# Kernel tuning notes

Measured on AMD Instinct MI355X. Metric: run time of the kernel, lower is better.

Reference implementation:

```python
import jax, jax.numpy as jnp
from jax import lax
import numpy as np

D_MODEL = 2048
BATCH = 4
SEQ = 4096
DEPTH = 4

N_MIXERS = 2
D_FF = 5632
SWA_HEAD_DIM = 64
SWA_HEADS = D_MODEL // SWA_HEAD_DIM
SWA_KV_HEADS = SWA_HEADS // 8
SWA_WINDOW = 128
SWA_IN = (SWA_HEADS + 2 * SWA_KV_HEADS) * SWA_HEAD_DIM
NSA_HEAD_DIM = 128
NSA_HEADS = D_MODEL // NSA_HEAD_DIM
NSA_KV_HEADS = 4
CMP_BLOCK = 32
CMP_STRIDE = 16
CMP_HIDDEN = 2 * NSA_HEAD_DIM
SLC_BLOCK = 64
SLC_TOP_N = 16
NSA_WINDOW = 512
NSA_IN = NSA_HEADS * NSA_HEAD_DIM + 6 * NSA_KV_HEADS * NSA_HEAD_DIM + 3 * NSA_HEADS
ATTN_BLOCK = 128
SEL_CHUNK = 32
ROPE_THETA = 500000.0
ROPE_FRACTION = 4
NORM_EPS = 1e-6
NEG_INF = -1e30
FORCE_SCORE = 1e9
TINY = 1e-30
MAX_START_POS = 1024


def rms_norm(x, g):
    xf = x.astype(jnp.float32)
    y = xf * lax.rsqrt(jnp.mean(xf * xf, axis=-1, keepdims=True) + NORM_EPS)
    return (y * g).astype(x.dtype)


def partial_rope(x, pos):
    d = x.shape[-1]
    rd = d // ROPE_FRACTION
    half = rd // 2
    inv = 1.0 / (ROPE_THETA ** (jnp.arange(half, dtype=jnp.float32) * (2.0 / rd)))
    ang = pos.astype(jnp.float32)[..., None] * inv
    ang = ang.reshape(ang.shape[:2] + (1,) * (x.ndim - 3) + (half,))
    cos, sin = jnp.cos(ang), jnp.sin(ang)
    x1, x2, rest = x[..., :half], x[..., half:rd], x[..., rd:]
    rot = jnp.concatenate([x1 * cos - x2 * sin, x2 * cos + x1 * sin], axis=-1).astype(x.dtype)
    return jnp.concatenate([rot, rest], axis=-1)


def swiglu(x, w_in, w_out):
    gate, up = jnp.split(x @ w_in, 2, axis=-1)
    return (jax.nn.silu(gate) * up) @ w_out


def banded_attention(q, k, v, window, sinks=None):
    B, T, G, R, d = q.shape
    nb = T // ATTN_BLOCK
    P = window // ATTN_BLOCK
    qb = q.reshape(B, nb, ATTN_BLOCK, G, R, d)
    pad = ((0, 0), (P, 0), (0, 0), (0, 0), (0, 0))
    kb = jnp.pad(k.reshape(B, nb, ATTN_BLOCK, G, d), pad)
    vb = jnp.pad(v.reshape(B, nb, ATTN_BLOCK, G, d), pad)
    kw = jnp.concatenate([kb[:, s:s + nb] for s in range(P + 1)], axis=2)
    vw = jnp.concatenate([vb[:, s:s + nb] for s in range(P + 1)], axis=2)
    s = jnp.einsum('bnqgrd,bnkgd->bgrnqk', qb, kw).astype(jnp.float32) * (d ** -0.5)
    qi = jnp.arange(ATTN_BLOCK)[:, None]
    ki = jnp.arange((P + 1) * ATTN_BLOCK)[None, :]
    rel = qi + P * ATTN_BLOCK - ki
    kpos = jnp.arange(nb)[:, None, None] * ATTN_BLOCK - P * ATTN_BLOCK + ki
    mask = (rel >= 0) & (rel < window) & (kpos >= 0)
    s = jnp.where(mask, s, NEG_INF)
    if sinks is None:
        p = jax.nn.softmax(s, axis=-1)
    else:
        sink_col = jnp.broadcast_to(sinks.astype(jnp.float32)[:, :, None, None, None], s.shape[:-1] + (1,))
        p = jax.nn.softmax(jnp.concatenate([s, sink_col], axis=-1), axis=-1)[..., :-1]
    o = jnp.einsum('bgrnqk,bnkgd->bnqgrd', p.astype(v.dtype), vw)
    return o.reshape(B, T, G, R, d)


def swa_mixer(x, positions, w_in, q_norm, k_norm, sinks, w_out):
    B, T, _ = x.shape
    G, d = SWA_KV_HEADS, SWA_HEAD_DIM
    R = SWA_HEADS // G
    q, k, v = jnp.split(x @ w_in, [SWA_HEADS * d, (SWA_HEADS + G) * d], axis=-1)
    q = partial_rope(rms_norm(q.reshape(B, T, G, R, d), q_norm), positions)
    k = partial_rope(rms_norm(k.reshape(B, T, G, d), k_norm), positions)
    o = banded_attention(q, k, v.reshape(B, T, G, d), SWA_WINDOW, sinks.reshape(G, R))
    return o.reshape(B, T, SWA_HEADS * d) @ w_out


def compress(t, pe, w1, w2, idx):
    blocks = t[:, idx] + pe[:, None, :]
    hdn = jax.nn.silu(jnp.einsum('bnlgd,ldh->bngh', blocks, w1))
    return jnp.einsum('bngh,hd->bngd', hdn, w2)


def compressed_attention(q, k, v, positions, k_norm, pe_k, w1_k, w2_k, pe_v, w1_v, w2_v):
    B, T, G, R, d = q.shape
    n_cmp = (T - CMP_BLOCK) // CMP_STRIDE + 1
    starts = jnp.arange(n_cmp) * CMP_STRIDE
    idx = starts[:, None] + jnp.arange(CMP_BLOCK)[None, :]
    end_idx = starts + CMP_BLOCK - 1
    k_c = partial_rope(rms_norm(compress(k, pe_k, w1_k, w2_k, idx), k_norm), positions[:, end_idx])
    v_c = compress(v, pe_v, w1_v, w2_v, idx)
    s = jnp.einsum('btgrd,bngd->bgrtn', q, k_c).astype(jnp.float32) * (d ** -0.5)
    mask = end_idx[None, :] <= jnp.arange(T)[:, None]
    s = jnp.where(mask, s, NEG_INF)
    e = jnp.exp(s - jnp.max(s, axis=-1, keepdims=True)) * mask
    p = e / jnp.maximum(jnp.sum(e, axis=-1, keepdims=True), TINY)
    o = jnp.einsum('bgrtn,bngd->btgrd', p.astype(v.dtype), v_c)
    return o, p


def select_blocks(p_cmp, T):
    n_cmp = p_cmp.shape[-1]
    n_slc = T // SLC_BLOCK
    cs = jnp.arange(n_cmp)[:, None] * CMP_STRIDE
    ss = jnp.arange(n_slc)[None, :] * SLC_BLOCK
    overlap = ((cs < ss + SLC_BLOCK) & (cs + CMP_BLOCK > ss)).astype(jnp.float32)
    imp = jnp.einsum('bgrtn,nj->bgtj', p_cmp, overlap)
    t = jnp.arange(T)[:, None]
    j = jnp.arange(n_slc)[None, :]
    cur = t // SLC_BLOCK
    forced = (j == 0) | (j == cur) | (j == cur - 1)
    imp = jnp.where(forced, FORCE_SCORE, jnp.where(j * SLC_BLOCK <= t, imp, NEG_INF))
    _, idx = lax.top_k(imp, min(SLC_TOP_N, n_slc))
    return idx.transpose(0, 2, 1, 3)


def selected_attention(q, k, v, blk_idx):
    B, T, G, R, d = q.shape
    n_slc = T // SLC_BLOCK
    n_top = blk_idx.shape[-1]
    kb = k.reshape(B, n_slc, SLC_BLOCK, G, d).transpose(0, 3, 1, 2, 4)
    vb = v.reshape(B, n_slc, SLC_BLOCK, G, d).transpose(0, 3, 1, 2, 4)
    nc = T // SEL_CHUNK
    qc = q.reshape(B, nc, SEL_CHUNK, G, R, d).transpose(1, 0, 2, 3, 4, 5)
    ic = blk_idx.reshape(B, nc, SEL_CHUNK, G, n_top).transpose(1, 0, 2, 3, 4)
    tc = jnp.arange(T).reshape(nc, SEL_CHUNK)
    b_ix = jnp.arange(B)[:, None, None, None]
    g_ix = jnp.arange(G)[None, None, :, None]

    def chunk(args):
        q_, i_, t_ = args
        k_sel = kb[b_ix, g_ix, i_]
        v_sel = vb[b_ix, g_ix, i_]
        s = jnp.einsum('bcgrd,bcgnld->bcgrnl', q_, k_sel).astype(jnp.float32) * (d ** -0.5)
        kpos = i_[..., None] * SLC_BLOCK + jnp.arange(SLC_BLOCK)
        mask = (kpos <= t_[None, :, None, None, None])[:, :, :, None]
        s = jnp.where(mask, s, NEG_INF)
        p = jax.nn.softmax(s.reshape(s.shape[:4] + (n_top * SLC_BLOCK,)), axis=-1).reshape(s.shape)
        return jnp.einsum('bcgrnl,bcgnld->bcgrd', p.astype(v.dtype), v_sel)

    o = lax.map(chunk, (qc, ic, tc))
    return o.transpose(1, 0, 2, 3, 4, 5).reshape(B, T, G, R, d)


def nsa_mixer(x, positions, w_in, q_norm, k_norm, pe_k, w1_k, w2_k, pe_v, w1_v, w2_v, w_out):
    B, T, _ = x.shape
    H, G, d = NSA_HEADS, NSA_KV_HEADS, NSA_HEAD_DIM
    R = H // G
    splits = np.cumsum([H * d] + [G * d] * 6).tolist()
    q, kc, vc, ks, vs, kw, vw, gates = jnp.split(x @ w_in, splits, axis=-1)
    q = partial_rope(rms_norm(q.reshape(B, T, G, R, d), q_norm), positions)
    kc, vc, ks, vs, kw, vw = [t.reshape(B, T, G, d) for t in (kc, vc, ks, vs, kw, vw)]
    o_cmp, p_cmp = compressed_attention(q, kc, vc, positions, k_norm, pe_k, w1_k, w2_k, pe_v, w1_v, w2_v)
    ks = partial_rope(rms_norm(ks, k_norm), positions)
    o_slc = selected_attention(q, ks, vs, select_blocks(p_cmp, T))
    kw = partial_rope(rms_norm(kw, k_norm), positions)
    o_win = banded_attention(q, kw, vw, NSA_WINDOW)
    g = jax.nn.sigmoid(gates.reshape(B, T, 3, G, R))[..., None]
    o = g[:, :, 0] * o_cmp + g[:, :, 1] * o_slc + g[:, :, 2] * o_win
    return o.reshape(B, T, H * d) @ w_out


def setup_inputs(seed: int = 0) -> dict:
    key = jax.random.key(seed)
    k = jax.random.split(key, 24)
    n_swa = len(range(0, DEPTH, N_MIXERS))
    n_nsa = len(range(1, DEPTH, N_MIXERS))

    def dense(kk, shape, fan_in):
        return jax.random.normal(kk, shape, jnp.float32) * (fan_in ** -0.5)

    def gain(kk, shape):
        return 1.0 + 0.02 * jax.random.normal(kk, shape, jnp.float32)

    hd = NSA_HEAD_DIM
    x = jax.random.normal(k[0], (BATCH, SEQ, D_MODEL), jnp.float32)
    positions = (jax.random.randint(k[1], (BATCH, 1), 0, MAX_START_POS, dtype=jnp.int32)
                 + jnp.arange(SEQ, dtype=jnp.int32)[None, :])
    return {
        'x': x,
        'positions': positions,
        'ffn1_norm': gain(k[2], (DEPTH, D_MODEL)),
        'ffn1_w_in': dense(k[3], (DEPTH, D_MODEL, 2 * D_FF), D_MODEL),
        'ffn1_w_out': dense(k[4], (DEPTH, D_FF, D_MODEL), D_FF),
        'mix_norm': gain(k[5], (DEPTH, D_MODEL)),
        'ffn2_norm': gain(k[6], (DEPTH, D_MODEL)),
        'ffn2_w_in': dense(k[7], (DEPTH, D_MODEL, 2 * D_FF), D_MODEL),
        'ffn2_w_out': dense(k[8], (DEPTH, D_FF, D_MODEL), D_FF),
        'swa_w_in': dense(k[9], (n_swa, D_MODEL, SWA_IN), D_MODEL),
        'swa_q_norm': gain(k[10], (n_swa, SWA_HEAD_DIM)),
        'swa_k_norm': gain(k[11], (n_swa, SWA_HEAD_DIM)),
        'swa_sinks': jax.random.normal(k[12], (n_swa, SWA_HEADS), jnp.float32),
        'swa_w_out': dense(k[13], (n_swa, SWA_HEADS * SWA_HEAD_DIM, D_MODEL), SWA_HEADS * SWA_HEAD_DIM),
        'nsa_w_in': dense(k[14], (n_nsa, D_MODEL, NSA_IN), D_MODEL),
        'nsa_q_norm': gain(k[15], (n_nsa, hd)),
        'nsa_k_norm': gain(k[16], (n_nsa, hd)),
        'nsa_cmp_pe_k': 0.1 * jax.random.normal(k[17], (n_nsa, CMP_BLOCK, hd), jnp.float32),
        'nsa_cmp_w1_k': dense(k[18], (n_nsa, CMP_BLOCK, hd, CMP_HIDDEN), CMP_BLOCK * hd),
        'nsa_cmp_w2_k': dense(k[19], (n_nsa, CMP_HIDDEN, hd), CMP_HIDDEN),
        'nsa_cmp_pe_v': 0.1 * jax.random.normal(k[20], (n_nsa, CMP_BLOCK, hd), jnp.float32),
        'nsa_cmp_w1_v': dense(k[21], (n_nsa, CMP_BLOCK, hd, CMP_HIDDEN), CMP_BLOCK * hd),
        'nsa_cmp_w2_v': dense(k[22], (n_nsa, CMP_HIDDEN, hd), CMP_HIDDEN),
        'nsa_w_out': dense(k[23], (n_nsa, NSA_HEADS * hd, D_MODEL), NSA_HEADS * hd),
    }


def reference(x, positions, ffn1_norm, ffn1_w_in, ffn1_w_out, mix_norm, ffn2_norm, ffn2_w_in, ffn2_w_out,
              swa_w_in, swa_q_norm, swa_k_norm, swa_sinks, swa_w_out,
              nsa_w_in, nsa_q_norm, nsa_k_norm, nsa_cmp_pe_k, nsa_cmp_w1_k, nsa_cmp_w2_k,
              nsa_cmp_pe_v, nsa_cmp_w1_v, nsa_cmp_w2_v, nsa_w_out):
    h = x
    for i in range(DEPTH):
        h = h + 0.5 * swiglu(rms_norm(h, ffn1_norm[i]), ffn1_w_in[i], ffn1_w_out[i])
        hn = rms_norm(h, mix_norm[i])
        j = i // N_MIXERS
        if i % N_MIXERS == 0:
            h = h + swa_mixer(hn, positions, swa_w_in[j], swa_q_norm[j], swa_k_norm[j], swa_sinks[j], swa_w_out[j])
        else:
# ... rest of the reference not shown
```

## Files before the change

kernel.hip:

```cpp
#include <hip/hip_runtime.h>
#include <cstdio>
#include <cstdint>

#define DI __device__ __forceinline__
#define GAS __attribute__((address_space(1)))
#define LAS __attribute__((address_space(3)))

#ifndef RES_LO
#define RES_LO 0
#endif
#ifndef NSTAGES
#define NSTAGES 12
#endif

typedef unsigned short bf16_t;
typedef short bf16x8 __attribute__((ext_vector_type(8)));
typedef short s16x4 __attribute__((ext_vector_type(4)));
typedef float f32x4 __attribute__((ext_vector_type(4)));
typedef float f32x2 __attribute__((ext_vector_type(2)));
typedef float f32x16 __attribute__((ext_vector_type(16)));
typedef unsigned u32x4 __attribute__((ext_vector_type(4)));
typedef unsigned u32x2 __attribute__((ext_vector_type(2)));

constexpr int NB = 4, T = 4096, DM = 2048, M = NB * T, DFF = 5632, NFF = 2 * DFF, DEPTH = 4;
// ... 687 lines not shown
        for (int tk = gw; tk < 128; tk += NGW) { const int L2 = tk >> 6, kvi = (tk >> 5) & 1, l = tk & 31;
            const float* pe = (kvi ? arg_in<20>() : arg_in<17>()) + (size_t)L2 * 32 * 128 + l * 128;
            const float* w1 = (kvi ? arg_in<21>() : arg_in<18>()) + (size_t)L2 * 4096 * 256 + (size_t)l * 128 * 256;
            f32x4 acc = {0.f, 0.f, 0.f, 0.f};
            for (int d = 0; d < 128; ++d) { const float p = ((const GAS float*)pe)[d]; const f32x4 w = ((const GAS f32x4*)(w1 + (size_t)d * 256))[lane]; acc += w * p; }
            ((GAS f32x4*)(wsb + WS_BIASP + (size_t)(L2 * 2 + kvi) * SZ_BIASP + (size_t)l * 256 * 4))[lane] = acc;
        }
    }
    int off = gw;
    for (int jo = 0; jo < NJOBS_PRO; ++jo) {
        const int j = (int)JOB_ORDER[jo];
        TJob J; get_job(j, J);
        const int nitems = (J.K / 64) * (J.ndst / 64);
        int it = off;
        for (; it < nitems; it += NGW) transpose_item(J, scr, it, lane);
        off = it - nitems;
    }
}

DI void convert_deferred(LAS unsigned char* lds, int L2, int idx, int NIDLE, int wave, int lane) {
    LAS float* scr = (LAS float*)(lds + wave * 16640);
    const int gw = idx * NWAVES + wave, NGW = NIDLE * NWAVES;
    int off = gw;
#pragma unroll 1
    for (int q = 0; q < 2; ++q) {
        const int j = q == 0 ? 17 + 4 * L2 : 3 + 8 * L2;
        TJob J; get_job(j, J);
        const int nitems = (J.K / 64) * (J.ndst / 64);
        int it = off;
        for (; it < nitems; it += NGW) transpose_item(J, scr, it, lane);
        off = it - nitems;
    }
}

template <int CTRL> DI float dppf(float v) { return __builtin_bit_cast(float, __builtin_amdgcn_update_dpp(0, __builtin_bit_cast(int, v), CTRL, 0xF, 0xF, false)); }
template <int LPR> DI float row_sum(float ss) {
    ss += dppf<0xB1>(ss); ss += dppf<0x4E>(ss); ss += dppf<0x141>(ss);
    if constexpr (LPR == 16) ss += dppf<0x140>(ss);
    return ss;
}
template <int HD> DI void norm_rope8(float (&x)[8], const float* gain, const float* tab  , int sub) {
    constexpr int LPR = HD / 8, HALFR = HD / 8;
    float ss = 0.f;
#pragma unroll
    for (int e = 0; e < 8; ++e) ss += x[e] * x[e];
    if constexpr (HD == 64) ss = row_sum<LPR>(ss); else {
#pragma unroll
    for (int o = 1; o < LPR; o <<= 1) ss += __shfl_xor(ss, o); }
    const float rs = rsqrtf(ss * (1.0f / HD) + EPS);
#pragma unroll
    for (int e = 0; e < 8; ++e) x[e] = x[e] * rs * ((const GAS float*)gain)[sub * 8 + e];
    constexpr int XL = HALFR / 8;
    float y[8];
#pragma unroll
    for (int e = 0; e < 8; ++e) { if constexpr (HD == 64) y[e] = dppf<XL == 1 ? 0xB1 : 0x4E>(x[e]); else y[e] = __shfl_xor(x[e], XL); }
    if (sub < 2 * XL) {
        const bool first = sub < XL; const int i0 = (sub & (XL - 1)) * 8;
#pragma unroll
        for (int e = 0; e < 8; ++e) { const float cs = ((const GAS float*)tab)[i0 + e], sn = ((const GAS float*)tab)[HALFR + i0 + e];
            x[e] = first ? (x[e] * cs - y[e] * sn) : (x[e] * cs + y[e] * sn); }
    }
}
template <int D> DI void qnorm_rope(att::Core<D>& c, const float* gain, const float* tab, int hi) {
    constexpr int ND = D / 16, HALFR = D / 8;
    float x[ND][8]; float ss = 0.f;
#pragma unroll
    for (int d0 = 0; d0 < ND; ++d0) { const u32x4 w = __builtin_bit_cast(u32x4, c.qr[d0]);
        x[d0][0] = bflo(w.x); x[d0][1] = bfhi(w.x); x[d0][2] = bflo(w.y); x[d0][3] = bfhi(w.y); x[d0][4] = bflo(w.z); x[d0][5] = bfhi(w.z); x[d0][6] = bflo(w.w); x[d0][7] = bfhi(w.w);
#pragma unroll
        for (int e = 0; e < 8; ++e) ss += x[d0][e] * x[d0][e]; }
    ss = sum_xor32(ss);
    const float rs = __builtin_amdgcn_rsqf(ss * (1.0f / D) + EPS);
#pragma unroll
    for (int d0 = 0; d0 < ND; ++d0) { const f32x4 ga = *(const GAS f32x4*)(gain + d0 * 16 + hi * 8), gb = *(const GAS f32x4*)(gain + d0 * 16 + hi * 8 + 4);
#pragma unroll
        for (int e = 0; e < 8; ++e) x[d0][e] = x[d0][e] * rs * (e < 4 ? ga[e] : gb[e - 4]); }
    if constexpr (D == 64) {
        const f32x4 ca = *(const GAS f32x4*)(tab), cb = *(const GAS f32x4*)(tab + 4), sa = *(const GAS f32x4*)(tab + HALFR), sb = *(const GAS f32x4*)(tab + HALFR + 4);
#pragma unroll
        for (int e = 0; e < 8; ++e) { const float cs = e < 4 ? ca[e] : cb[e - 4], sn = e < 4 ? sa[e] : sb[e - 4];
            auto rr = __builtin_amdgcn_permlane32_swap(__float_as_uint(x[0][e]), __float_as_uint(x[0][e]), false, false);
            const float y = __uint_as_float(hi ? rr[0] : rr[1]);
            x[0][e] = hi ? (x[0][e] * cs + y * sn) : (x[0][e] * cs - y * sn); }
    } else {
        const f32x4 ca = *(const GAS f32x4*)(tab + hi * 8), cb = *(const GAS f32x4*)(tab + hi * 8 + 4), sa = *(const GAS f32x4*)(tab + HALFR + hi * 8), sb = *(const GAS f32x4*)(tab + HALFR + hi * 8 + 4);
#pragma unroll
        for (int e = 0; e < 8; ++e) { const float cs = e < 4 ? ca[e] : cb[e - 4], sn = e < 4 ? sa[e] : sb[e - 4];
            const float x1 = x[0][e], x2 = x[1][e]; x[0][e] = x1 * cs - x2 * sn; x[1][e] = x2 * cs + x1 * sn; }
    }
#pragma unroll
    for (int d0 = 0; d0 < ND; ++d0) { u32x4 w; w.x = cvtpk(x[d0][0], x[d0][1]); w.y = cvtpk(x[d0][2], x[d0][3]); w.z = cvtpk(x[d0][4], x[d0][5]); w.w = cvtpk(x[d0][6], x[d0][7]); c.qr[d0] = __builtin_bit_cast(bf16x8, w); }
}
struct KxNone { DI void apply(att::StgH<64>&, int, int) const {} DI void apply(att::StgH<128>&, int, int) const {} };
struct KxNorm64 { const float* gain; const float* tab;
    DI void apply(att::StgH<64>& s, int tile, int tid) const {
        const int sr = tid >> 3, sub = tid & 7; const u32x4 w = __builtin_bit_cast(u32x4, s.x[0]); float x[8];
        x[0] = bflo(w.x); x[1] = bfhi(w.x); x[2] = bflo(w.y); x[3] = bfhi(w.y); x[4] = bflo(w.z); x[5] = bfhi(w.z); x[6] = bflo(w.w); x[7] = bfhi(w.w);
        norm_rope8<64>(x, gain, tab + (size_t)(64 * tile + sr) * 16, sub);
        u32x4 o; o.x = cvtpk(x[0], x[1]); o.y = cvtpk(x[2], x[3]); o.z = cvtpk(x[4], x[5]); o.w = cvtpk(x[6], x[7]); s.x[0] = __builtin_bit_cast(bf16x8, o); }
    DI void apply(att::StgH<128>&, int, int) const {} };
DI void ld8(const bf16_t* p, float (&x)[8]) { const u32x4 w = *(const GAS u32x4*)p; x[0] = bflo(w.x); x[1] = bfhi(w.x); x[2] = bflo(w.y); x[3] = bfhi(w.y); x[4] = bflo(w.z); x[5] = bfhi(w.z); x[6] = bflo(w.w); x[7] = bfhi(w.w); }
DI void st8(bf16_t* p, const float (&x)[8]) { u32x4 w; w.x = cvtpk(x[0], x[1]); w.y = cvtpk(x[2], x[3]); w.z = cvtpk(x[4], x[5]); w.w = cvtpk(x[6], x[7]); *(GAS u32x4*)p = w; }

DI void nsa_normrope(int L2, int gw, int NGW, int lane) {
    unsigned char* const wsb = arg_ws();
    bf16_t* qkv = (bf16_t*)(wsb + WS_ACT); const float* tab = (const float*)(wsb + WS_ROPE128);
    const float* kg = arg_in<16>() + L2 * 128;
    const int grp = lane >> 4, sub = lane & 15;
    float gn[8];
#pragma unroll
    for (int e = 0; e < 8; ++e) gn[e] = ((const GAS float*)kg)[sub * 8 + e];
    const bool roper = sub < 4, first = sub < 2; const int i0 = (sub & 1) * 8;
    const long nrows = (long)M * 8, stride = (long)NGW * 4;
    for (long hr0 = (long)gw * 4 + grp; hr0 < nrows; hr0 += stride * 4) {
        u32x4 w[4]; f32x4 ca[4], cb[4], sa[4], sb[4]; bf16_t* p[4]; bool ok[4];
#pragma unroll
        for (int u = 0; u < 4; ++u) { const long hr = hr0 + u * stride; ok[u] = hr < nrows; const long hq = ok[u] ? hr : hr0;
            const int m = (int)(hq >> 3), j = (int)(hq & 7); const int col = j < 4 ? NS_KS + j * 128 : NS_KW + (j - 4) * 128;
            p[u] = qkv + (size_t)m * NS_N + col + sub * 8; w[u] = *(const GAS u32x4*)p[u];
            const float* t = tab + (size_t)m * 32 + i0;
            ca[u] = *(const GAS f32x4*)t; cb[u] = *(const GAS f32x4*)(t + 4); sa[u] = *(const GAS f32x4*)(t + 16); sb[u] = *(const GAS f32x4*)(t + 20); }
#pragma unroll
        for (int u = 0; u < 4; ++u) {
            float x[8]; x[0] = bflo(w[u].x); x[1] = bfhi(w[u].x); x[2] = bflo(w[u].y); x[3] = bfhi(w[u].y); x[4] = bflo(w[u].z); x[5] = bfhi(w[u].z); x[6] = bflo(w[u].w); x[7] = bfhi(w[u].w);
            float ss = 0.f;
#pragma unroll
            for (int e = 0; e < 8; ++e) ss += x[e] * x[e];
            ss = row_sum<16>(ss);
            const float rs = rsqrtf(ss * (1.0f / 128) + EPS);
#pragma unroll
            for (int e = 0; e < 8; ++e) x[e] = x[e] * rs * gn[e];
            float y[8];
#pragma unroll
            for (int e = 0; e < 8; ++e) y[e] = dppf<0x4E>(x[e]);
            if (roper) {
#pragma unroll
                for (int e = 0; e < 8; ++e) { const float cs = e < 4 ? ca[u][e] : cb[u][e - 4], sn = e < 4 ? sa[u][e] : sb[u][e - 4];
                    x[e] = first ? (x[e] * cs - y[e] * sn) : (x[e] * cs + y[e] * sn); }
            }
            if (ok[u]) st8(p[u], x);
        }
    }
}

struct SeqRange { int lo, hi; DI bool first(int& j) const { j = lo; return lo <= hi; } DI bool next(int j, int& jn) const { jn = j + 1; return jn <= hi; } };
struct MaskWin { int t, w, tmin, tmax;
    DI bool ok(int, int key) const { return key <= t && key > t - w; }
    DI bool partial(int j) const { return !(64 * j + 63 <= tmin && 64 * j > tmax - w); }
    DI bool rowok(int) const { return true; } };
DI void swa_attention(int L2, char* lds, int vcu, int G, int tid, int wave, int lane) {
#define SWA_QKV ((const bf16_t*)(arg_ws() + WS_ACT))
#define SWA_RTAB ((const float*)(arg_ws() + WS_ROPE64))
    const int r32 = lane & 31, hi = lane >> 5;
    float* ws = (float*)(lds + 32768) + wave * 64;
    bf16_t* stg = (bf16_t*)(lds + 32768 + 2048) + wave * 2048;
    constexpr int NU = NB * 4 * (T / 32);
    const int per = (NU + G - 1) / G;
    for (int ui = 0; ui < per; ++ui) {
        const int u = vcu * per + ui; if (u >= NU) break;
        const int bg = u / (T / 32), qt = u % (T / 32), b = bg >> 2, g = bg & 3;
        const int t0 = qt * 32, t = t0 + r32, h = 8 * g + wave;
        att::Core<64> c;
        att::load_q<64>(c, SWA_QKV + (size_t)(b * T + t) * SW_N + h * 64, hi);
        qnorm_rope<64>(c, arg_in<10>() + L2 * 64, SWA_RTAB + (size_t)(b * T + t) * 16, hi);
        const float sink = ((const GAS float*)(arg_in<12>() + L2 * 32))[h];
        att::core_reset<64>(c, sink * 8.0f, 1.0f);
        SeqRange seq; seq.lo = (t0 - 127) < 0 ? 0 : ((t0 - 127) >> 6); seq.hi = (t0 + 31) >> 6;
        MaskWin mk; mk.t = t; mk.w = 128; mk.tmin = t0; mk.tmax = t0 + 31;
        KxNorm64 kx; kx.gain = arg_in<11>() + L2 * 64; kx.tab = SWA_RTAB + (size_t)b * T * 16;
        att::run_tiles<64, true>(c, lds, ws, SWA_QKV + (size_t)b * T * SW_N + 2048 + g * 64, SWA_QKV + (size_t)b * T * SW_N + 2304 + g * 64, SW_N, seq, mk, kx, tid, lane);
        if (hi == 0) ws[r32] = fast_rcp(c.l_reg);
        LDS_WAIT();
#pragma unroll
        for (int r = 0; r < 16; ++r) { const int orow = att::crow(r, hi); const float f = ws[orow];
#pragma unroll
            for (int d0 = 0; d0 < 2; ++d0) stg[orow * 64 + d0 * 32 + r32] = f2bf1(c.o[d0][r] * f); }
        LDS_WAIT();
#pragma unroll
        for (int i = 0; i < 4; ++i) { const int row = i * 8 + (lane >> 3), ch = lane & 7; const u32x4 v = *(const u32x4*)(stg + row * 64 + ch * 8);
            *(GAS u32x4*)((bf16_t*)(arg_ws() + WS_OB) + (size_t)(b * T + t0 + row) * DM + h * 64 + ch * 8) = v; }
        LDS_WAIT();
    }
}

DI void nsa_compress(int L2, char* lds, int vcu, int G, int tid, int wave, int lane) {
    unsigned char* const wsb = arg_ws(); const float* const kgain = arg_in<16>() + L2 * 128;
    const bf16_t* qkv = (const bf16_t*)(wsb + WS_ACT);
    const int r32 = lane & 31, hi = lane >> 5;
    char* abuf = lds; bf16_t* hid = (bf16_t*)(lds + 65536); float* outf = (float*)(lds + 65536 + 17408);
    const int sn = tid >> 4, sc16 = tid & 15;
    for (int it = vcu; it < 256; it += G) {
        const int kvi = it >> 7, bg = (it >> 3) & 15, nt = it & 7, b = bg >> 2, g = bg & 3, n0 = nt * 32;
        const bf16_t* w1t = (const bf16_t*)(wsb + WS_W1 + (size_t)(L2 * 2 + kvi) * SZ_W1);
        const bf16_t* w2t = (const bf16_t*)(wsb + WS_W2 + (size_t)(L2 * 2 + kvi) * SZ_W2);
        const float* biasp = (const float*)(wsb + WS_BIASP + (size_t)(L2 * 2 + kvi) * SZ_BIASP);
        const int colb = (kvi ? NS_VC : NS_KC) + g * 128;
        f32x16 acc;
#pragma unroll
        for (int r = 0; r < 16; ++r) acc[r] = 0.f;
        const bf16_t* brow = w1t + ((size_t)wave * 256 * 64 + lane) * 8;
        bf16x8 areg[8];
#define CMP_ALOAD(ck) do { _Pragma("unroll") for (int i_ = 0; i_ < 8; ++i_) { int tok_ = 16 * (n0 + sn) + 8 * (ck) + i_; tok_ = tok_ > T - 1 ? T - 1 : tok_; \
            areg[i_] = *(const GAS bf16x8*)(qkv + (size_t)(b * T + tok_) * NS_N + colb + sc16 * 8); } } while (0)
#define CMP_BLOAD(dst, l2) do { _Pragma("unroll") for (int q_ = 0; q_ < 16; ++q_) dst[q_] = *(const GAS bf16x8*)(brow + (size_t)(16 * (l2) + q_) * 512); } while (0)
        CMP_ALOAD(0);
        bf16x8 bA[16], bB[16];
        CMP_BLOAD(bA, 0);
        __syncthreads();
        for (int ck = 0; ck < 4; ++ck) {
#pragma unroll
            for (int i = 0; i < 8; ++i) *(bf16x8*)(abuf + i * 8192 + att::koff<128>(sn, sc16 * 16)) = areg[i];
            __syncthreads();
            if (ck < 3) CMP_ALOAD(ck + 1);
#pragma unroll
            for (int p = 0; p < 4; ++p) {
                const int l2 = ck * 4 + p;
                if (p & 1) { if (l2 + 1 < 16) CMP_BLOAD(bA, l2 + 1); } else { CMP_BLOAD(bB, l2 + 1); }
#pragma unroll
                for (int q = 0; q < 16; ++q) {
                    const bf16x8 av = *(const bf16x8*)(abuf + (2 * p + (q >> 3)) * 8192 + att::koff<128>(r32, ((q & 7) * 16 + hi * 8) * 2));
                    acc = __builtin_amdgcn_mfma_f32_32x32x16_bf16(av, (p & 1) ? bB[q] : bA[q], acc, 0, 0, 0);
                }
            }
            __syncthreads();
        }
#undef CMP_ALOAD
#undef CMP_BLOAD
        float bias = 0.f;
        { float bl[32];
#pragma unroll
          for (int l = 0; l < 32; ++l) bl[l] = ((const GAS float*)biasp)[l * 256 + 32 * wave + r32];
#pragma unroll
          for (int l = 0; l < 32; ++l) bias += bl[l]; }
#pragma unroll
        for (int r = 0; r < 16; ++r) hid[att::crow(r, hi) * 264 + 32 * wave + r32] = f2bf1(silu(acc[r] + bias));
        __syncthreads();
        if (wave < 4) {
            f32x16 o2;
#pragma unroll
            for (int r = 0; r < 16; ++r) o2[r] = 0.f;
            const bf16_t* b2 = w2t + (size_t)(32 * wave + r32) * 256 + hi * 8;
#pragma unroll
            for (int k0 = 0; k0 < 16; ++k0) {
                const bf16x8 av = *(const bf16x8*)(hid + r32 * 264 + k0 * 16 + hi * 8);
                const bf16x8 bv = *(const GAS bf16x8*)(b2 + k0 * 16);
                o2 = __builtin_amdgcn_mfma_f32_32x32x16_bf16(av, bv, o2, 0, 0, 0);
            }
#pragma unroll
            for (int r = 0; r < 16; ++r) outf[att::crow(r, hi) * 132 + 32 * wave + r32] = o2[r];
        }
        __syncthreads();
        {
            const int grp = lane >> 4, sub = lane & 15, row = wave * 4 + grp, nn = n0 + row;
            float x[8];
#pragma unroll
            for (int e = 0; e < 8; ++e) x[e] = outf[row * 132 + sub * 8 + e];
            if (kvi == 0) {
                int tok = 16 * nn + 31; tok = tok > T - 1 ? T - 1 : tok;
                norm_rope8<128>(x, kgain, (const float*)(wsb + WS_ROPE128) + (size_t)(b * T + tok) * 32, sub);
            }
            bf16_t* dst = (bf16_t*)(wsb + (kvi ? WS_VC : WS_KC)) + ((size_t)(b * 256 + nn) * 4 + g) * 128 + sub * 8;
            st8(dst, x);
        }
    }
    __syncthreads();
}

DI void nsa_gates(int L2, char* lds, int vcu, int G, int wave, int lane) {
    unsigned char* const wsb = arg_ws();
    const int j16 = lane & 15, q4 = lane >> 4, kp = wave & 1, pr = wave >> 1;
    float* part = (float*)lds + (pr & 1) * (24 * 64);
    for (int base = 0; base < M / 32; base += 2 * G) {
        if (base == 0) {
            const int s0 = wave >= 4 ? (wave - 4) * 3 : 12 + wave, ns = wave >= 4 ? 3 : 1;
#pragma unroll 1
            for (int sl = 0; sl < ns; ++sl) nsa_normrope(L2, vcu * 16 + s0 + sl, G * 16, lane);
        }
        const int it = base + pr * G + vcu; const bool valid = wave < 4 && it < M / 32;
        const int row0 = it * 32;
        f32x4 c[2][3];
#pragma unroll
        for (int rb = 0; rb < 2; ++rb)
#pragma unroll
            for (int cb = 0; cb < 3; ++cb) c[rb][cb] = (f32x4){0.f, 0.f, 0.f, 0.f};
        if (valid) {
            const bf16_t* hb = (const bf16_t*)(wsb + WS_HB); const bf16_t* wg = (const bf16_t*)(wsb + WS_WG + (size_t)L2 * SZ_WG);
            const bf16_t* hp = hb + (size_t)(row0 + j16) * 256 + q4 * 8;
            const bf16_t* wp = wg + (size_t)j16 * DM + q4 * 8;
#pragma unroll 4
            for (int kk = 0; kk < DM / 64; ++kk) { const int ks = kp * (DM / 64) + kk;
                const bf16_t* hk = hp + (size_t)(ks >> 3) * ((size_t)M * 256) + (ks & 7) * 32;
                const bf16x8 h0 = *(const GAS bf16x8*)hk, h1 = *(const GAS bf16x8*)(hk + 16 * 256);
                const bf16x8 w0 = *(const GAS bf16x8*)(wp + ks * 32), w1 = *(const GAS bf16x8*)(wp + (size_t)16 * DM + ks * 32), w2 = *(const GAS bf16x8*)(wp + (size_t)32 * DM + ks * 32);
                c[0][0] = __builtin_amdgcn_mfma_f32_16x16x32_bf16(w0, h0, c[0][0], 0, 0, 0); c[0][1] = __builtin_amdgcn_mfma_f32_16x16x32_bf16(w1, h0, c[0][1], 0, 0, 0); c[0][2] = __builtin_amdgcn_mfma_f32_16x16x32_bf16(w2, h0, c[0][2], 0, 0, 0);
                c[1][0] = __builtin_amdgcn_mfma_f32_16x16x32_bf16(w0, h1, c[1][0], 0, 0, 0); c[1][1] = __builtin_amdgcn_mfma_f32_16x16x32_bf16(w1, h1, c[1][1], 0, 0, 0); c[1][2] = __builtin_amdgcn_mfma_f32_16x16x32_bf16(w2, h1, c[1][2], 0, 0, 0);
            }
            if (kp) {
#pragma unroll
                for (int rb = 0; rb < 2; ++rb)
#pragma unroll
                    for (int cb = 0; cb < 3; ++cb)
#pragma unroll
                        for (int e = 0; e < 4; ++e) part[((rb * 3 + cb) * 4 + e) * 64 + lane] = c[rb][cb][e];
            }
        }
        __syncthreads();
        if (valid && kp == 0) {
            const float* rowss = (const float*)(wsb + WS_ROWSS); float* gates = (float*)(wsb + WS_GATES);
#pragma unroll
            for (int rb = 0; rb < 2; ++rb) {
                float s = 0.f;
#pragma unroll
                for (int q = 0; q < 8; ++q) s += ((const GAS float*)rowss)[(size_t)(q4 * 8 + q) * M + row0 + rb * 16 + j16];
                s = sum_xor32(sum_xor16(s));
                const float rs = __builtin_amdgcn_rsqf(s * (1.0f / DM) + EPS);
#pragma unroll
                for (int cb = 0; cb < 3; ++cb) { f32x4 v;
#pragma unroll
                    for (int e = 0; e < 4; ++e) v[e] = (c[rb][cb][e] + part[((rb * 3 + cb) * 4 + e) * 64 + lane]) * rs;
                    *(GAS f32x4*)(gates + (size_t)(row0 + rb * 16 + j16) * 48 + cb * 16 + 4 * q4) = v; }
            }
        }
        __syncthreads();
    }
}

struct MaskCmp { int t; DI bool ok(int, int n) const { return 16 * n + 31 <= t; } DI bool partial(int) const { return true; } DI bool rowok(int) const { return true; } };
struct MaskSel { int t, qt; unsigned long long sel;
    DI bool ok(int, int key) const { return key <= t; }
    DI bool partial(int j) const { return j >= qt; }
    DI bool rowok(int j) const { return ((sel >> j) & 1ull) != 0ull; } };
struct SeqBits { unsigned long long bits; DI bool first(int& j) const { if (!bits) return false; j = __builtin_ctzll(bits); return true; }
    DI bool next(int j, int& jn) const { const unsigned long long rest = j >= 63 ? 0ull : (bits >> (j + 1)); if (!rest) return false; jn = j + 1 + __builtin_ctzll(rest); return true; } };
constexpr int NSL_KV = 0, NSL_OST = 65536, NSL_IMP = 135168, NSL_WS = 151552, NSL_SEL = 153600;
static_assert(NSL_OST + 8 * 32 * 136 * 2 <= NSL_IMP && NSL_IMP + 8 * 2048 <= NSL_WS && NSL_SEL + 512 <= MISC_OFF, "nsa LDS map");
DI void nsa_stage_out(att::Core<128>& c, bf16_t* stg, float* ws, float fac, bool first, int r32, int hi) {
    if (hi == 0) ws[r32] = fac;
    LDS_WAIT();
#pragma unroll
    for (int r = 0; r < 16; ++r) { const int orow = att::crow(r, hi); const float f = ws[orow];
#pragma unroll
        for (int d0 = 0; d0 < 4; ++d0) { bf16_t* p = stg + orow * 136 + d0 * 32 + r32; float v = c.o[d0][r] * f; if (!first) v += bf2f(*p); *p = f2bf1(v); } }
    LDS_WAIT();
}
DI void nsa_attention(int L2, char* lds, int vcu, int G, int tid, int wave, int lane) {
#define NSA_QKV ((const bf16_t*)(arg_ws() + WS_ACT))
#define NSA_KC ((const bf16_t*)(arg_ws() + WS_KC))
#define NSA_VC ((const bf16_t*)(arg_ws() + WS_VC))
    const int r32 = lane & 31, hi = lane >> 5, tl = r32 >> 2, r = r32 & 3;
    float* ws = (float*)(lds + NSL_WS) + wave * 64;
    bf16_t* stg = (bf16_t*)(lds + NSL_OST) + wave * (32 * 136);
    float* imp = (float*)(lds + NSL_IMP) + wave * 512;
    unsigned long long* selm = (unsigned long long*)(lds + NSL_SEL);
    constexpr float C = 0.088388347648318440f * 1.4426950408889634f;
    const int nper = (G == 256) ? 4 : (1024 + G - 1) / G;
    for (int ui = 0; ui < nper; ++ui) {
        int bg, qt;
        if (G == 256) { const int s = vcu & 15; bg = vcu >> 4; qt = ui == 0 ? s : (ui == 1 ? 31 - s : (ui == 2 ? 32 + s : 63 - s)); }
        else { const int u = ui * G + vcu; if (u >= 1024) break; bg = u >> 6; qt = u & 63; }
        const int b = bg >> 2, g = bg & 3, t0 = qt * 64, t = t0 + 8 * wave + tl, h = 4 * g + r;
        const bf16_t* rowp = NSA_QKV + (size_t)(b * T + t) * NS_N;
        att::Core<128> c;
        att::load_q<128>(c, rowp + h * 128, hi);
        qnorm_rope<128>(c, arg_in<15>() + L2 * 128, (const float*)(arg_ws() + WS_ROPE128) + (size_t)(b * T + t) * 32, hi);
#define NSA_GATE(k_) sigmoidf_(((const GAS float*)(arg_ws() + WS_GATES))[(size_t)(b * T + t) * 48 + h + 16 * (k_)])
        const int ncmp_tiles = (4 * qt + 3 + 63) >> 6;
        {
            att::core_reset<128>(c, att::M_INIT, 0.f);
            SeqRange seq; seq.lo = 0; seq.hi = ncmp_tiles - 1;
            MaskCmp mk; mk.t = t;
            att::run_tiles<128, false>(c, lds + NSL_KV, ws, NSA_KC + (size_t)b * 256 * 512 + g * 128, NSA_VC + (size_t)b * 256 * 512 + g * 128, 512, seq, mk, KxNone(), tid, lane);
            const bool has = (t >= 31) && c.l_reg > 0.f;
            nsa_stage_out(c, stg, ws, has ? NSA_GATE(0) * fast_rcp(c.l_reg) : 0.f, true, r32, hi);
        }
        unsigned long long mysel, usel;
        if (qt < 16) { mysel = (2ull << qt) - 1ull; usel = mysel; }
        else {
            const float inv_l = (c.l_reg > 0.f) ? fast_rcp(c.l_reg) : 0.f, mC = -c.m_reg * C;
            float carry = 0.f;
            for (int j = 0; j < ncmp_tiles; ++j) {
                att::StgH<128> s; att::stg_ld<128>(s, NSA_KC + (size_t)(b * 256 + 64 * j) * 512 + g * 128, 512, tid);
                __syncthreads();
                att::stg_wrK<128>(s, lds + NSL_KV, tid);
                __syncthreads();
                f32x16 p0, p1; att::qkt<128>(p0, p1, lds + NSL_KV, c.qr, r32, hi);
#pragma unroll
                for (int q = 0; q < 16; ++q) { const int n = 64 * j + att::crow(q, hi);
                    p0[q] = (16 * n + 31 <= t) ? fast_exp2(fmaf(p0[q], C, mC)) * inv_l : 0.f;
                    p1[q] = (16 * (n + 32) + 31 <= t) ? fast_exp2(fmaf(p1[q], C, mC)) * inv_l : 0.f; }
                float own0[4], own1[4], pl0[4], pl1[4];
#pragma unroll
                for (int q = 0; q < 4; ++q) { own0[q] = (p0[4 * q] + p0[4 * q + 1]) + (p0[4 * q + 2] + p0[4 * q + 3]); own1[q] = (p1[4 * q] + p1[4 * q + 1]) + (p1[4 * q + 2] + p1[4 * q + 3]);
                    pl0[q] = __shfl_xor(p0[4 * q + 3], 32); pl1[q] = __shfl_xor(p1[4 * q + 3], 32); }
                if (hi == 1) {
#pragma unroll
                    for (int q = 0; q < 4; ++q) { own0[q] += pl0[q]; own1[q] += pl1[q]; }
                } else {
                    own0[0] += carry; own1[0] += pl0[3];
#pragma unroll
                    for (int q = 1; q < 4; ++q) { own0[q] += pl0[q - 1]; own1[q] += pl1[q - 1]; }
                    carry = pl1[3];
                }
#pragma unroll
                for (int q = 0; q < 4; ++q) { own0[q] += __shfl_xor(own0[q], 1); own0[q] += __shfl_xor(own0[q], 2); own1[q] += __shfl_xor(own1[q], 1); own1[q] += __shfl_xor(own1[q], 2); }
                if (r == 0) {
#pragma unroll
                    for (int q = 0; q < 4; ++q) { imp[tl * 64 + 16 * j + 2 * q + hi] = own0[q]; imp[tl * 64 + 16 * j + 8 + 2 * q + hi] = own1[q]; }
                }
            }
            LDS_WAIT();
            const int tk = lane >> 3, sub = lane & 7;
            float v[8]; int cnt[8];
#pragma unroll
            for (int e = 0; e < 8; ++e) { v[e] = imp[tk * 64 + 8 * e + sub]; cnt[e] = 0; }
            for (int J2 = 1; J2 <= qt - 2; ++J2) { const float x = imp[tk * 64 + J2];
#pragma unroll
                for (int e = 0; e < 8; ++e) { const int J = 8 * e + sub; cnt[e] += (x > v[e] || (x == v[e] && J2 < J)) ? 1 : 0; } }
            unsigned long long m64 = 0ull;
#pragma unroll
            for (int e = 0; e < 8; ++e) { const int J = 8 * e + sub;
                const bool sel = (J == 0) || (J == qt) || (J == qt - 1) || (J >= 1 && J <= qt - 2 && cnt[e] < 13);
                const unsigned long long bal = __ballot(sel);
                m64 |= ((bal >> (8 * tk)) & 0xffull) << (8 * e); }
            if (sub == 0) selm[wave * 8 + tk] = m64;
            __syncthreads();
            mysel = selm[wave * 8 + tl];
            unsigned long long uu = selm[lane];
#pragma unroll
            for (int o = 1; o < 64; o <<= 1) { const unsigned lo_ = __shfl_xor((unsigned)uu, o), hi_ = __shfl_xor((unsigned)(uu >> 32), o); uu |= ((unsigned long long)hi_ << 32) | lo_; }
            usel = ((unsigned long long)__builtin_amdgcn_readfirstlane((unsigned)(uu >> 32)) << 32) | (unsigned)__builtin_amdgcn_readfirstlane((unsigned)uu);
        }
        {
            att::core_reset<128>(c, att::M_INIT, 0.f);
            SeqBits seq; seq.bits = usel;
            MaskSel mk; mk.t = t; mk.qt = qt; mk.sel = mysel;
            att::run_tiles<128, false>(c, lds + NSL_KV, ws, NSA_QKV + (size_t)b * T * NS_N + NS_KS + g * 128, NSA_QKV + (size_t)b * T * NS_N + NS_VS + g * 128, NS_N, seq, mk, KxNone(), tid, lane);
            nsa_stage_out(c, stg, ws, NSA_GATE(1) * fast_rcp(c.l_reg), false, r32, hi);
        }
        {
            att::core_reset<128>(c, att::M_INIT, 0.f);
            SeqRange seq; seq.lo = qt - 8 < 0 ? 0 : qt - 8; seq.hi = qt;
            MaskWin mk; mk.t = t; mk.w = 512; mk.tmin = t0; mk.tmax = t0 + 63;
            att::run_tiles<128, false>(c, lds + NSL_KV, ws, NSA_QKV + (size_t)b * T * NS_N + NS_KW + g * 128, NSA_QKV + (size_t)b * T * NS_N + NS_VW + g * 128, NS_N, seq, mk, KxNone(), tid, lane);
            nsa_stage_out(c, stg, ws, NSA_GATE(2) * fast_rcp(c.l_reg), false, r32, hi);
        }
#pragma unroll
        for (int i = 0; i < 8; ++i) { const int row = i * 4 + (lane >> 4), ch = lane & 15; const u32x4 v = *(const u32x4*)(stg + row * 136 + ch * 8);
            *(GAS u32x4*)((bf16_t*)(arg_ws() + WS_OB) + (size_t)(b * T + t0 + 8 * wave + (row >> 2)) * DM + (4 * g + (row & 3)) * 128 + ch * 8) = v; }
        LDS_WAIT();
        __syncthreads();
    }
}

#define GRID_BAR() do { XcdBarrier bar_; bar_.bar = (unsigned*)(arg_ws() + WS_CTL) + CW_BAR; bar_.x = xb_xcc_id(); bar_.st = (volatile LAS unsigned*)((LAS unsigned char*)lds + MISC_OFF) + 8; xcd_barrier(bar_, wave_s == 0 && lane_id_v() == 0); } while (0)
#define LIGHT_BAR() do { XcdBarrier bar_; bar_.bar = (unsigned*)(arg_ws() + WS_CTL) + CW_BAR; bar_.x = xb_xcc_id(); bar_.st = (volatile LAS unsigned*)((LAS unsigned char*)lds + MISC_OFF) + 8; if (((volatile LAS unsigned*)((LAS unsigned char*)lds + MISC_OFF))[12]) xcd_barrier_local(bar_, wave_s == 0 && lane_id_v() == 0); else xcd_barrier(bar_, wave_s == 0 && lane_id_v() == 0); } while (0)
__global__ void __launch_bounds__(NWAVES * 64, 2) fwd_kernel(Args args) {
    extern __shared__ __attribute__((aligned(16))) unsigned char lds[];
    LAS unsigned char* ldsl = (LAS unsigned char*)lds;
    const int wave_s = __builtin_amdgcn_readfirstlane((int)threadIdx.x >> 6);
    {
        const int tid = threadIdx.x;
        volatile LAS unsigned* MISC = (volatile LAS unsigned*)(ldsl + MISC_OFF);
        for (int u = tid; u < (LDS_BYTES - MISC_OFF) / 4; u += NWAVES * 64) MISC[u] = 0u;
        __syncthreads();
        (void)xcd_barrier_post((unsigned*)(arg_ws() + WS_CTL) + CW_BAR, MISC + 8);
        { int bxs = blockIdx.x; asm volatile("" : "+s"(bxs)); if (tid == 0) __hip_atomic_store((unsigned*)(arg_ws() + WS_CTL + 8192) + bxs, xb_xcc_id() + 1u, __ATOMIC_RELAXED, __HIP_MEMORY_SCOPE_AGENT); }
    }
#define TIDV int tid_ = wave_s * 64 + lane_id_v(); asm volatile("" : "+v"(tid_)); int G_ = gridDim.x, bx_ = blockIdx.x; asm volatile("" : "+s"(G_), "+s"(bx_)); const int tid = tid_, lane = tid & 63, wave = __builtin_amdgcn_readfirstlane(tid >> 6); const int G = G_, bx = bx_, vcu = (G % 8 == 0) ? (bx % 8) * (G / 8) + bx / 8 : bx; (void)tid; (void)lane; (void)wave; (void)vcu
#ifndef NO_PRO
    { TIDV; prologue(ldsl, vcu, G, wave, lane); }
#endif
    GRID_BAR();
    {
        unsigned* xt = (unsigned*)(arg_ws() + WS_CTL + 8192);
// ... 115 lines not shown
```

Measured before the change: 10.37 ms.

## Share SWA K/V tiles across 64-query units with double-buffered LDS; retile NSA gates

The sliding-window attention now processes 64-query units. It stages up to three normalized K tiles and their V tiles into double-buffered LDS, with the next unit's K prefetched into registers, and reuses them for both 32-query halves. This removes redundant K/V loads and K norm/rope work that were repeated per 32-query tile. The NSA gate projection switches from 16x16x32 MFMAs to 32x32x16 MFMAs, computing 64 gate columns (48 used), and moves the norm/rope work onto idle waves. The costs are wasted gate columns, higher LDS footprint and register pressure, and an extra block barrier.

```diff
diff --git a/kernel.hip b/kernel.hip
--- a/kernel.hip
+++ b/kernel.hip
@@ -863,35 +863,65 @@
 #define SWA_QKV ((const bf16_t*)(arg_ws() + WS_ACT))
 #define SWA_RTAB ((const float*)(arg_ws() + WS_ROPE64))
     const int r32 = lane & 31, hi = lane >> 5;
-    float* ws = (float*)(lds + 32768) + wave * 64;
-    bf16_t* stg = (bf16_t*)(lds + 32768 + 2048) + wave * 2048;
-    constexpr int NU = NB * 4 * (T / 32);
+    constexpr int KB = 8192, BUFB = 49152;
+    float* ws = (float*)(lds + 98304) + wave * 64;
+    bf16_t* stg = (bf16_t*)(lds + 98304 + 2048) + wave * 2048;
+    constexpr int NU = NB * 4 * (T / 64);
     const int per = (NU + G - 1) / G;
+    att::StgH<64> sk0, sk1, sk2;
+#define SWA_TILES_LD(u_) do { const int bg_ = (u_) / (T / 64), q_ = (u_) % (T / 64), jl_ = q_ - 2 < 0 ? 0 : q_ - 2, n_ = q_ - jl_ + 1; \
+        const bf16_t* Kg_ = SWA_QKV + (size_t)(bg_ >> 2) * T * SW_N + 2048 + (bg_ & 3) * 64 + (size_t)64 * jl_ * SW_N; \
+        att::stg_ld<64>(sk0, Kg_, SW_N, tid); \
+        if (n_ > 1) att::stg_ld<64>(sk1, Kg_ + (size_t)64 * SW_N, SW_N, tid); \
+        if (n_ > 2) att::stg_ld<64>(sk2, Kg_ + (size_t)128 * SW_N, SW_N, tid); } while (0)
+    if (vcu * per < NU) SWA_TILES_LD(vcu * per);
     for (int ui = 0; ui < per; ++ui) {
         const int u = vcu * per + ui; if (u >= NU) break;
-        const int bg = u / (T / 32), qt = u % (T / 32), b = bg >> 2, g = bg & 3;
-        const int t0 = qt * 32, t = t0 + r32, h = 8 * g + wave;
-        att::Core<64> c;
-        att::load_q<64>(c, SWA_QKV + (size_t)(b * T + t) * SW_N + h * 64, hi);
-        qnorm_rope<64>(c, arg_in<10>() + L2 * 64, SWA_RTAB + (size_t)(b * T + t) * 16, hi);
+        const int bg = u / (T / 64), q64 = u % (T / 64), b = bg >> 2, g = bg & 3;
+        const int t0 = q64 * 64, h = 8 * g + wave, jlo = q64 - 2 < 0 ? 0 : q64 - 2, ntl = q64 - jlo + 1;
+        char* const Kl = lds + (ui & 1) * BUFB; char* const Vl = Kl + 3 * KB;
+        {
+            KxNorm64 kx; kx.gain = arg_in<11>() + L2 * 64; kx.tab = SWA_RTAB + (size_t)b * T * 16;
+            att::StgH<64> sv0, sv1, sv2;
+            const bf16_t* Vg = SWA_QKV + (size_t)b * T * SW_N + 2304 + g * 64 + (size_t)64 * jlo * SW_N;
+            att::stg_ld<64>(sv0, Vg, SW_N, tid); if (ntl > 1) att::stg_ld<64>(sv1, Vg + (size_t)64 * SW_N, SW_N, tid); if (ntl > 2) att::stg_ld<64>(sv2, Vg + (size_t)128 * SW_N, SW_N, tid);
+            kx.apply(sk0, jlo, tid); att::stg_wrK<64>(sk0, Kl, tid);
+            if (ntl > 1) { kx.apply(sk1, jlo + 1, tid); att::stg_wrK<64>(sk1, Kl + KB, tid); }
+            if (ntl > 2) { kx.apply(sk2, jlo + 2, tid); att::stg_wrK<64>(sk2, Kl + 2 * KB, tid); }
+            att::stg_wrV<64>(sv0, Vl, tid); if (ntl > 1) att::stg_wrV<64>(sv1, Vl + KB, tid); if (ntl > 2) att::stg_wrV<64>(sv2, Vl + 2 * KB, tid);
+        }
+        __syncthreads();
+        if (ui + 1 < per && u + 1 < NU) SWA_TILES_LD(u + 1);
+        const int vb0 = (int)(uintptr_t)Vl + att::v_rd_base(lane);
         const float sink = ((const GAS float*)(arg_in<12>() + L2 * 32))[h];
-        att::core_reset<64>(c, sink * 8.0f, 1.0f);
-        SeqRange seq; seq.lo = (t0 - 127) < 0 ? 0 : ((t0 - 127) >> 6); seq.hi = (t0 + 31) >> 6;
-        MaskWin mk; mk.t = t; mk.w = 128; mk.tmin = t0; mk.tmax = t0 + 31;
-        KxNorm64 kx; kx.gain = arg_in<11>() + L2 * 64; kx.tab = SWA_RTAB + (size_t)b * T * 16;
-        att::run_tiles<64, true>(c, lds, ws, SWA_QKV + (size_t)b * T * SW_N + 2048 + g * 64, SWA_QKV + (size_t)b * T * SW_N + 2304 + g * 64, SW_N, seq, mk, kx, tid, lane);
-        if (hi == 0) ws[r32] = fast_rcp(c.l_reg);
-        LDS_WAIT();
-#pragma unroll
-        for (int r = 0; r < 16; ++r) { const int orow = att::crow(r, hi); const float f = ws[orow];
-#pragma unroll
-            for (int d0 = 0; d0 < 2; ++d0) stg[orow * 64 + d0 * 32 + r32] = f2bf1(c.o[d0][r] * f); }
-        LDS_WAIT();
-#pragma unroll
-        for (int i = 0; i < 4; ++i) { const int row = i * 8 + (lane >> 3), ch = lane & 7; const u32x4 v = *(const u32x4*)(stg + row * 64 + ch * 8);
-            *(GAS u32x4*)((bf16_t*)(arg_ws() + WS_OB) + (size_t)(b * T + t0 + row) * DM + h * 64 + ch * 8) = v; }
-        LDS_WAIT();
-    }
+#pragma unroll 1
+        for (int hb = 0; hb < 2; ++hb) {
+            const int tq0 = t0 + 32 * hb, t = tq0 + r32;
+            att::Core<64> c;
+            att::load_q<64>(c, SWA_QKV + (size_t)(b * T + t) * SW_N + h * 64, hi);
+            qnorm_rope<64>(c, arg_in<10>() + L2 * 64, SWA_RTAB + (size_t)(b * T + t) * 16, hi);
+            att::core_reset<64>(c, sink * 8.0f, 1.0f);
+            MaskWin mk; mk.t = t; mk.w = 128; mk.tmin = tq0; mk.tmax = tq0 + 31;
+#pragma unroll 1
+            for (int sl = 0; sl < ntl; ++sl) {
+                f32x16 p0, p1; att::qkt<64>(p0, p1, Kl + sl * KB, c.qr, r32, hi);
+                att::tile_finish<64>(c, p0, p1, jlo + sl, mk, ws, vb0 + sl * KB, r32, hi);
+            }
+            if (hi == 0) ws[r32] = fast_rcp(c.l_reg);
+            LDS_WAIT();
+#pragma unroll
+            for (int r = 0; r < 16; ++r) { const int orow = att::crow(r, hi); const float f = ws[orow];
+#pragma unroll
+                for (int d0 = 0; d0 < 2; ++d0) stg[orow * 64 + d0 * 32 + r32] = f2bf1(c.o[d0][r] * f); }
+            LDS_WAIT();
+#pragma unroll
+            for (int i = 0; i < 4; ++i) { const int row = i * 8 + (lane >> 3), ch = lane & 7; const u32x4 v = *(const u32x4*)(stg + row * 64 + ch * 8);
+                *(GAS u32x4*)((bf16_t*)(arg_ws() + WS_OB) + (size_t)(b * T + tq0 + row) * DM + h * 64 + ch * 8) = v; }
+            LDS_WAIT();
+        }
+    }
+#undef SWA_TILES_LD
+    __syncthreads();
 }
 
 DI void nsa_compress(int L2, char* lds, int vcu, int G, int tid, int wave, int lane) {
@@ -979,58 +1009,42 @@
 
 DI void nsa_gates(int L2, char* lds, int vcu, int G, int wave, int lane) {
     unsigned char* const wsb = arg_ws();
-    const int j16 = lane & 15, q4 = lane >> 4, kp = wave & 1, pr = wave >> 1;
-    float* part = (float*)lds + (pr & 1) * (24 * 64);
+    const int r32 = lane & 31, hi = lane >> 5, kp = wave & 1, pr = wave >> 1;
+    float* part = (float*)lds + (pr & 1) * (32 * 64);
     for (int base = 0; base < M / 32; base += 2 * G) {
-        if (base == 0) {
-            const int s0 = wave >= 4 ? (wave - 4) * 3 : 12 + wave, ns = wave >= 4 ? 3 : 1;
-#pragma unroll 1
-            for (int sl = 0; sl < ns; ++sl) nsa_normrope(L2, vcu * 16 + s0 + sl, G * 16, lane);
-        }
         const int it = base + pr * G + vcu; const bool valid = wave < 4 && it < M / 32;
         const int row0 = it * 32;
-        f32x4 c[2][3];
-#pragma unroll
-        for (int rb = 0; rb < 2; ++rb)
-#pragma unroll
-            for (int cb = 0; cb < 3; ++cb) c[rb][cb] = (f32x4){0.f, 0.f, 0.f, 0.f};
+        f32x16 a0, a1;
+#pragma unroll
+        for (int r = 0; r < 16; ++r) { a0[r] = 0.f; a1[r] = 0.f; }
         if (valid) {
             const bf16_t* hb = (const bf16_t*)(wsb + WS_HB); const bf16_t* wg = (const bf16_t*)(wsb + WS_WG + (size_t)L2 * SZ_WG);
-            const bf16_t* hp = hb + (size_t)(row0 + j16) * 256 + q4 * 8;
-            const bf16_t* wp = wg + (size_t)j16 * DM + q4 * 8;
-#pragma unroll 4
-            for (int kk = 0; kk < DM / 64; ++kk) { const int ks = kp * (DM / 64) + kk;
-                const bf16_t* hk = hp + (size_t)(ks >> 3) * ((size_t)M * 256) + (ks & 7) * 32;
-                const bf16x8 h0 = *(const GAS bf16x8*)hk, h1 = *(const GAS bf16x8*)(hk + 16 * 256);
-                const bf16x8 w0 = *(const GAS bf16x8*)(wp + ks * 32), w1 = *(const GAS bf16x8*)(wp + (size_t)16 * DM + ks * 32), w2 = *(const GAS bf16x8*)(wp + (size_t)32 * DM + ks * 32);
-                c[0][0] = __builtin_amdgcn_mfma_f32_16x16x32_bf16(w0, h0, c[0][0], 0, 0, 0); c[0][1] = __builtin_amdgcn_mfma_f32_16x16x32_bf16(w1, h0, c[0][1], 0, 0, 0); c[0][2] = __builtin_amdgcn_mfma_f32_16x16x32_bf16(w2, h0, c[0][2], 0, 0, 0);
-                c[1][0] = __builtin_amdgcn_mfma_f32_16x16x32_bf16(w0, h1, c[1][0], 0, 0, 0); c[1][1] = __builtin_amdgcn_mfma_f32_16x16x32_bf16(w1, h1, c[1][1], 0, 0, 0); c[1][2] = __builtin_amdgcn_mfma_f32_16x16x32_bf16(w2, h1, c[1][2], 0, 0, 0);
+            const bf16_t* ap = hb + (size_t)(row0 + r32) * 256 + hi * 8;     const bf16_t* b0 = wg + (size_t)r32 * DM + hi * 8; const bf16_t* b1 = b0 + (size_t)32 * DM;
+#pragma unroll 8
+            for (int kk = 0; kk < DM / 32; ++kk) { const int ks = kp * (DM / 32) + kk;
+                const bf16x8 av = *(const GAS bf16x8*)(ap + (size_t)(ks >> 4) * ((size_t)M * 256) + (ks & 15) * 16), bv0 = *(const GAS bf16x8*)(b0 + ks * 16), bv1 = *(const GAS bf16x8*)(b1 + ks * 16);
+                a0 = __builtin_amdgcn_mfma_f32_32x32x16_bf16(av, bv0, a0, 0, 0, 0);
+                a1 = __builtin_amdgcn_mfma_f32_32x32x16_bf16(av, bv1, a1, 0, 0, 0);
             }
             if (kp) {
 #pragma unroll
-                for (int rb = 0; rb < 2; ++rb)
-#pragma unroll
-                    for (int cb = 0; cb < 3; ++cb)
-#pragma unroll
-                        for (int e = 0; e < 4; ++e) part[((rb * 3 + cb) * 4 + e) * 64 + lane] = c[rb][cb][e];
-            }
-        }
+                for (int r = 0; r < 16; ++r) { part[r * 64 + lane] = a0[r]; part[(16 + r) * 64 + lane] = a1[r]; }
+            }
+        } else if (wave >= 4 && base == 0) nsa_normrope(L2, vcu * 4 + wave - 4, G * 4, lane);
         __syncthreads();
         if (valid && kp == 0) {
             const float* rowss = (const float*)(wsb + WS_ROWSS); float* gates = (float*)(wsb + WS_GATES);
 #pragma unroll
-            for (int rb = 0; rb < 2; ++rb) {
-                float s = 0.f;
-#pragma unroll
-                for (int q = 0; q < 8; ++q) s += ((const GAS float*)rowss)[(size_t)(q4 * 8 + q) * M + row0 + rb * 16 + j16];
-                s = sum_xor32(sum_xor16(s));
-                const float rs = __builtin_amdgcn_rsqf(s * (1.0f / DM) + EPS);
-#pragma unroll
-                for (int cb = 0; cb < 3; ++cb) { f32x4 v;
-#pragma unroll
-                    for (int e = 0; e < 4; ++e) v[e] = (c[rb][cb][e] + part[((rb * 3 + cb) * 4 + e) * 64 + lane]) * rs;
-                    *(GAS f32x4*)(gates + (size_t)(row0 + rb * 16 + j16) * 48 + cb * 16 + 4 * q4) = v; }
-            }
+            for (int r = 0; r < 16; ++r) { a0[r] += part[r * 64 + lane]; a1[r] += part[(16 + r) * 64 + lane]; }
+            float s = 0.f;
+#pragma unroll
+            for (int q = 0; q < 16; ++q) s += ((const GAS float*)rowss)[(size_t)(hi * 16 + q) * M + row0 + r32];
+            s = sum_xor32(s);
+            const float rs = __builtin_amdgcn_rsqf(s * (1.0f / DM) + EPS);
+#pragma unroll
+            for (int r = 0; r < 16; ++r) { const int row = att::crow(r, hi); const float rr = __shfl(rs, row);
+                ((GAS float*)gates)[(size_t)(row0 + row) * 48 + r32] = a0[r] * rr;
+                if (r32 < 16) ((GAS float*)gates)[(size_t)(row0 + row) * 48 + 32 + r32] = a1[r] * rr; }
         }
         __syncthreads();
     }
```

After: 10.30 ms, median of 3. Within noise of the previous version (-0.7%).
